# Performance work log

Measured on AMD Instinct MI355X. Metric: run time of the kernel, lower is better.

Reference implementation:

```python
import jax, jax.numpy as jnp
from jax import lax

D_MODEL = 1024
BATCH = 16
SEQ = 256
DEPTH = 4
DEC_BATCH = 4
DEC_SEQ = 2048
PAST_LEN = 512

GRID_W = 64
HEAD_DIM = 64
N_Q_HEADS = 8
N_KV_HEADS = 2
Q_PER_KV = N_Q_HEADS // N_KV_HEADS
ATTN_W = N_Q_HEADS * HEAD_DIM
KV_W = N_KV_HEADS * HEAD_DIM
WINDOW = 128
BLOCK = 128
ATTN_SCALE = 0.125
ROPE_THETA = 10000.0
NEG = -1e30
RWKV_HEADS = 4
RWKV_W = RWKV_HEADS * HEAD_DIM
DECAY_RANK = 64
ICLR_RANK = 64
GATE_RANK = 128
SHIFT_WIDTH = 3
DECAY_SCALE = 0.6065306597126334
GN_EPS = 64e-5
RWKV_IN_W = 3 * RWKV_W + GATE_RANK + 2 * DECAY_RANK + 2 * ICLR_RANK
RWKV_SPLITS = (RWKV_W, 2 * RWKV_W, 3 * RWKV_W, 3 * RWKV_W + GATE_RANK,
               3 * RWKV_W + GATE_RANK + 2 * DECAY_RANK)
FNET_GROUPS = 4
FNET_W = FNET_GROUPS * HEAD_DIM
MIX_W = ATTN_W + RWKV_W + FNET_W
IN_W = ATTN_W + 2 * KV_W + RWKV_IN_W + FNET_W
IN_SPLITS = (ATTN_W, ATTN_W + KV_W, ATTN_W + 2 * KV_W, ATTN_W + 2 * KV_W + RWKV_IN_W)
D_FF = -(-8 * D_MODEL // (3 * 256)) * 256
RMS_EPS = 1e-6


def rmsnorm(x, g):
    xf = x.astype(jnp.float32)
    y = xf * lax.rsqrt(jnp.mean(xf * xf, axis=-1, keepdims=True) + RMS_EPS)
    return (y * g.astype(jnp.float32)).astype(x.dtype)


def modulate(h, shift, scale):
    return h * (1.0 + scale) + shift


def axial_rope(x):
    T = x.shape[1]
    n_rows = T // GRID_W
    row = jnp.repeat(jnp.arange(n_rows), GRID_W)
    col = jnp.tile(jnp.arange(GRID_W), n_rows)
    half = HEAD_DIM // 2
    quarter = half // 2
    inv = ROPE_THETA ** (-jnp.arange(quarter, dtype=jnp.float32) / quarter)

    def rot(xh, pos):
        ang = pos.astype(jnp.float32)[:, None] * inv[None, :]
        cos = jnp.cos(ang)[None, :, None, :]
        sin = jnp.sin(ang)[None, :, None, :]
        x1, x2 = xh[..., :quarter], xh[..., quarter:]
        return jnp.concatenate([x1 * cos - x2 * sin, x2 * cos + x1 * sin], axis=-1)

    xf = x.astype(jnp.float32)
    out = jnp.concatenate([rot(xf[..., :half], row), rot(xf[..., half:], col)], axis=-1)
    return out.astype(x.dtype)


def softmax_with_sink(s, sink):
    sk = sink.astype(jnp.float32).reshape(N_KV_HEADS, Q_PER_KV, 1, 1)
    m = jnp.maximum(jnp.max(s, axis=-1, keepdims=True), sk)
    e = jnp.exp(s - m)
    return e / (jnp.sum(e, axis=-1, keepdims=True) + jnp.exp(sk - m))


def context_attention(q, k, v, sink):
    B, C = q.shape[:2]
    nqb = C // BLOCK
    qb = jnp.moveaxis(q.reshape(B, nqb, BLOCK, N_KV_HEADS, Q_PER_KV, HEAD_DIM), 1, 0)
    kf = k.astype(jnp.float32)
    vf = v.astype(jnp.float32)

    def one_block(qblk):
        s = jnp.einsum('bqkgd,bckd->bkgqc', qblk.astype(jnp.float32), kf) * ATTN_SCALE
        p = softmax_with_sink(s, sink)
        return jnp.einsum('bkgqc,bckd->bqkgd', p, vf)

    o = lax.map(one_block, qb)
    return jnp.moveaxis(o, 0, 1).reshape(B, C, ATTN_W).astype(q.dtype)


def latent_attention(q, k, v, k_ctx, v_ctx, sink):
    B, T = q.shape[:2]
    nb = T // BLOCK
    qb = q.reshape(B, nb, BLOCK, N_KV_HEADS, Q_PER_KV, HEAD_DIM).astype(jnp.float32)
    pad = ((0, 0), (BLOCK, BLOCK), (0, 0), (0, 0))
    kp = jnp.pad(k, pad).reshape(B, nb + 2, BLOCK, N_KV_HEADS, HEAD_DIM)
    vp = jnp.pad(v, pad).reshape(B, nb + 2, BLOCK, N_KV_HEADS, HEAD_DIM)
    kband = jnp.concatenate([kp[:, :-2], kp[:, 1:-1], kp[:, 2:]], axis=2).astype(jnp.float32)
    vband = jnp.concatenate([vp[:, :-2], vp[:, 1:-1], vp[:, 2:]], axis=2).astype(jnp.float32)
    s_lat = jnp.einsum('bnqkgd,bnskd->bnkgqs', qb, kband) * ATTN_SCALE
    s_ctx = jnp.einsum('bnqkgd,bckd->bnkgqc', qb, k_ctx.astype(jnp.float32)) * ATTN_SCALE
    qi = jnp.arange(BLOCK)[:, None]
    kj = jnp.arange(3 * BLOCK)[None, :]
    in_window = jnp.abs(kj - BLOCK - qi) <= WINDOW
    kpos = jnp.arange(nb)[:, None, None] * BLOCK - BLOCK + kj[None]
    mask = in_window[None] & (kpos >= 0) & (kpos < T)
    s_lat = jnp.where(mask[None, :, None, None], s_lat, NEG)
    p = softmax_with_sink(jnp.concatenate([s_lat, s_ctx], axis=-1), sink)
    o = (jnp.einsum('bnkgqs,bnskd->bnqkgd', p[..., :3 * BLOCK], vband)
         + jnp.einsum('bnkgqc,bckd->bnqkgd', p[..., 3 * BLOCK:], v_ctx.astype(jnp.float32)))
    return o.reshape(B, T, ATTN_W).astype(q.dtype)


def centred_shift(u, w):
    T = u.shape[1]
    half = SHIFT_WIDTH // 2
    up = jnp.pad(u, ((0, 0), (half, half), (0, 0)))
    return sum(up[:, j:j + T] * w[j] for j in range(SHIFT_WIDTH))


def rwkv_heads(t):
    return t.reshape(t.shape[:-1] + (RWKV_HEADS, HEAD_DIM))


def rwkv_scan(s0, r, w, k, v, kk, a, reverse):
    def step(S, inp):
        r_t, w_t, k_t, v_t, kk_t, a_t = inp
        S = (S * w_t[:, :, None, :]
             - jnp.einsum('bhvk,bhk->bhv', S, kk_t)[..., None] * (kk_t * a_t)[:, :, None, :]
             + v_t[..., None] * k_t[:, :, None, :])
        return S, jnp.einsum('bhvk,bhk->bhv', S, r_t)

    xs = tuple(jnp.moveaxis(t, 1, 0) for t in (r, w, k, v, kk, a))
    s_fin, ys = lax.scan(step, s0, xs, reverse=reverse)
    return s_fin, jnp.moveaxis(ys, 0, 1)


def rwkv_mix(u, s_fwd, s_bwd, p):
    B, T = u.shape[:2]
    u = centred_shift(u, p['rwkv_shift_w']).astype(jnp.float32)
    r, k, v, gd, wd, ad = jnp.split(u, RWKV_SPLITS, axis=-1)
    wd = wd.reshape(B, T, 2, DECAY_RANK)
    ad = ad.reshape(B, T, 2, ICLR_RANK)
    log_w = -DECAY_SCALE * jax.nn.sigmoid(
        p['rwkv_w0'] + jnp.einsum('btdr,drc->btdc', jnp.tanh(wd), p['rwkv_w_up']))
    a = jax.nn.sigmoid(p['rwkv_a0'] + jnp.einsum('btdr,drc->btdc', ad, p['rwkv_a_up']))
    g = jax.nn.sigmoid(gd) @ p['rwkv_g_up']
    r, k, v = rwkv_heads(r), rwkv_heads(k), rwkv_heads(v)
    kk = k * rwkv_heads(p['rwkv_k_k'])
    kk = kk * lax.rsqrt(jnp.sum(kk * kk, axis=-1, keepdims=True) + 1e-12)
    k_a = rwkv_heads(p['rwkv_k_a'])
    ys = []
    finals = []
    for d, (s0, rev) in enumerate(((s_fwd, False), (s_bwd, True))):
        a_d = rwkv_heads(a[:, :, d])
        k_d = k * (1.0 + (a_d - 1.0) * k_a)
        s_fin, y_d = rwkv_scan(s0.astype(jnp.float32), r, jnp.exp(rwkv_heads(log_w[:, :, d])),
                               k_d, v, kk, a_d, rev)
        ys.append(y_d)
        finals.append(s_fin)
    y = ys[0] + ys[1]
    mean = jnp.mean(y, axis=-1, keepdims=True)
    var = jnp.mean(jnp.square(y - mean), axis=-1, keepdims=True)
    y = ((y - mean) * lax.rsqrt(var + GN_EPS)).reshape(B, T, RWKV_W) * p['rwkv_ln_g'] + p['rwkv_ln_b']
    bonus = (jnp.sum(r * k * p['rwkv_r_k'], axis=-1, keepdims=True) * v).reshape(B, T, RWKV_W)
    return (y + bonus) * g, finals[0], finals[1]


def fourier_mix(u):
    B, T = u.shape[:2]
    z = u.astype(jnp.float32).reshape(B, T, FNET_GROUPS, HEAD_DIM)
    y = jnp.fft.fftn(z, axes=(1, 3), norm='ortho').real
    return y.reshape(B, T, FNET_W).astype(u.dtype)


def split_projection(h, w_in):
    B, T = h.shape[:2]
    q, k, v, u_rwkv, u_fnet = jnp.split(h @ w_in, IN_SPLITS, axis=-1)
    q = q.reshape(B, T, N_Q_HEADS, HEAD_DIM)
    k = k.reshape(B, T, N_KV_HEADS, HEAD_DIM)
    v = v.reshape(B, T, N_KV_HEADS, HEAD_DIM)
    return q, k, v, u_rwkv, u_fnet


def merge_and_ffn(x, o_attn, o_rwkv, o_fnet, mod, p):
    _, _, g1, sh2, sc2, g2 = mod
    o = jnp.concatenate([o_attn.astype(x.dtype), o_rwkv.astype(x.dtype), o_fnet.astype(x.dtype)],
                        axis=-1) @ p['w_out']
    x = x + g1 * o
    h = modulate(rmsnorm(x, p['norm_ffn_g']), sh2, sc2)
    gt, up = jnp.split(h @ p['ffn_w_in'], 2, axis=-1)
    return x + g2 * ((jax.nn.silu(gt) * up) @ p['ffn_w_out'])


def context_layer(x, mod_vec, p):
    mod = jnp.split(mod_vec, 6, axis=-1)
    h = modulate(rmsnorm(x, p['norm_mix_g']), mod[0], mod[1])
    q, k, v, u_r, u_f = split_projection(h, p['w_in'])
    o_attn = context_attention(q, k, v, p['attn_sink'])
    s0 = jnp.zeros((x.shape[0], RWKV_HEADS, HEAD_DIM, HEAD_DIM), jnp.float32)
    o_rwkv, s_f, s_b = rwkv_mix(u_r, s0, s0, p)
    o_fnet = fourier_mix(u_f)
    x = merge_and_ffn(x, o_attn, o_rwkv, o_fnet, mod, p)
    return x, k, v, jnp.stack([s_f, s_b], axis=1)


def latent_layer(x, mod_vec, k_ctx, v_ctx, s_ctx, p):
    mod = jnp.split(mod_vec[:, None, :], 6, axis=-1)
    h = modulate(rmsnorm(x, p['norm_mix_g']), mod[0], mod[1])
    q, k, v, u_r, u_f = split_projection(h, p['w_in'])
    o_attn = latent_attention(axial_rope(q), axial_rope(k), v, k_ctx, v_ctx, p['attn_sink'])
    o_rwkv, _, _ = rwkv_mix(u_r, s_ctx[:, 0], s_ctx[:, 1], p)
    o_fnet = fourier_mix(u_f)
    return merge_and_ffn(x, o_attn, o_rwkv, o_fnet, mod, p)


def setup_inputs(seed: int = 0) -> dict:
    key = jax.random.key(seed)
    ks = jax.random.split(key, 28)

    def n(k, shape, s):
        return s * jax.random.normal(k, shape, jnp.float32)

    L = DEPTH
    return {
        'x_prompt': n(ks[0], (BATCH, SEQ, D_MODEL), 1.0),
        'x_sample': n(ks[1], (DEC_BATCH, DEC_SEQ, D_MODEL), 1.0),
        'cache_k': n(ks[2], (DEC_BATCH, L, PAST_LEN, N_KV_HEADS, HEAD_DIM), 1.0),
        'cache_v': n(ks[3], (DEC_BATCH, L, PAST_LEN, N_KV_HEADS, HEAD_DIM), 1.0),
        'state_rwkv': n(ks[4], (DEC_BATCH, L, 2, RWKV_HEADS, HEAD_DIM, HEAD_DIM), 0.5),
        'c': n(ks[5], (DEC_BATCH, D_MODEL), 1.0),
        'c_ctx': n(ks[6], (D_MODEL,), 1.0),
        'w_ada': n(ks[7], (L, D_MODEL, 6 * D_MODEL), 0.3 * D_MODEL ** -0.5),
        'b_ada': n(ks[8], (L, 6 * D_MODEL), 0.02),
        'norm_mix_g': 1.0 + n(ks[9], (L, D_MODEL), 0.05),
        'norm_ffn_g': 1.0 + n(ks[10], (L, D_MODEL), 0.05),
        'w_in': n(ks[11], (L, D_MODEL, IN_W), D_MODEL ** -0.5),
        'w_out': n(ks[12], (L, MIX_W, D_MODEL), MIX_W ** -0.5),
        'attn_sink': n(ks[13], (L, N_Q_HEADS), 0.5),
        'rwkv_shift_w': jnp.array([0.25, 0.5, 0.25], jnp.float32)[None, :, None]
# ... rest of the reference not shown
```

## Files before the change

kernel.hip:

```cpp
#include <hip/hip_runtime.h>
#include <hip/hip_cooperative_groups.h>
#include <cstdio>
#include <cstdint>
namespace cg = cooperative_groups;

#ifndef N_LAUNCH_MODE
#define N_LAUNCH_MODE 0
#endif

typedef _Float16 h16;
typedef _Float16 half8 __attribute__((ext_vector_type(8)));
typedef _Float16 half4 __attribute__((ext_vector_type(4)));
typedef float f32x16 __attribute__((ext_vector_type(16)));
typedef float f32x4 __attribute__((ext_vector_type(4)));
#define DI __device__ __forceinline__
#define MFMA16(a, b, c) __builtin_amdgcn_mfma_f32_32x32x16_f16((a), (b), (c), 0, 0, 0)

constexpr int DM = 1024, NTOK = 12288, NCTX = 4096, NL = 4, INW = 2176, DFF = 2816, RW = 256;
constexpr int SMEM_BYTES = 73728;
constexpr int NPH = 2 + NL * 10;

struct Params {
  const float *x_prompt, *x_sample, *cache_k, *cache_v, *state_rwkv, *c, *c_ctx, *w_ada, *b_ada, *norm_mix_g, *norm_ffn_g,
      *w_in, *w_out, *attn_sink, *shift_w, *w0, *w_up, *a0, *a_up, *g_up, *k_k, *k_a, *r_k, *ln_g, *ln_b, *ffn_w_in, *ffn_w_out, *norm_final_g;
// ... 115 lines not shown
#define DSR(dst, addr, off) asm volatile("ds_read_b128 %0, %1 offset:%2" : "=v"(dst) : "v"(addr), "n"(off))
#define COMPUTE(base) do { \
    f32x4 fa_[2], fb_[3], na_[2], nb_[3]; \
    { const unsigned ad_ = (base) + ((0 * 2 + h) ^ swz) * 16; DSR(fa_[0], ad_ + arow, 0); DSR(fa_[1], ad_ + arow, 4096); DSR(fb_[0], ad_ + brow, 16384); DSR(fb_[1], ad_ + brow, 20480); if (NTI == 3) DSR(fb_[2], ad_ + brow, 24576); } \
    _Pragma("unroll") for (int ks = 0; ks < 4; ++ks) { \
      if (ks < 3) { const unsigned ad_ = (base) + (((ks + 1) * 2 + h) ^ swz) * 16; DSR(na_[0], ad_ + arow, 0); DSR(na_[1], ad_ + arow, 4096); DSR(nb_[0], ad_ + brow, 16384); DSR(nb_[1], ad_ + brow, 20480); if (NTI == 3) DSR(nb_[2], ad_ + brow, 24576); \
                    if (NTI == 3) asm volatile("s_waitcnt lgkmcnt(5)" : "+v"(fa_[0]), "+v"(fa_[1]), "+v"(fb_[0]), "+v"(fb_[1]), "+v"(fb_[2])); \
                    else asm volatile("s_waitcnt lgkmcnt(4)" : "+v"(fa_[0]), "+v"(fa_[1]), "+v"(fb_[0]), "+v"(fb_[1])); } \
      else { if (NTI == 3) asm volatile("s_waitcnt lgkmcnt(0)" : "+v"(fa_[0]), "+v"(fa_[1]), "+v"(fb_[0]), "+v"(fb_[1]), "+v"(fb_[2])); \
             else asm volatile("s_waitcnt lgkmcnt(0)" : "+v"(fa_[0]), "+v"(fa_[1]), "+v"(fb_[0]), "+v"(fb_[1])); } \
      _Pragma("unroll") for (int fi_ = 0; fi_ < 2; ++fi_) _Pragma("unroll") for (int ti_ = 0; ti_ < NTI; ++ti_) \
        acc[fi_][ti_] = MFMA16(__builtin_bit_cast(half8, fa_[fi_]), __builtin_bit_cast(half8, fb_[ti_]), acc[fi_][ti_]); \
      fa_[0] = na_[0]; fa_[1] = na_[1]; fb_[0] = nb_[0]; fb_[1] = nb_[1]; if (NTI == 3) fb_[2] = nb_[2]; } } while (0)
  const unsigned s0 = (unsigned)(size_t)g_stage0, s1 = (unsigned)(size_t)g_stage1;
  const unsigned arow = (wf * 64 + r) * 128, brow = (wt * 32 * NTI + r) * 128;
  if (!pre_issued) STAGE(g_stage0, 0);
  asm volatile("s_waitcnt vmcnt(0)" ::: "memory");
  __syncthreads();
  for (int kt = 0; kt < nk; kt += 2) {
    if (kt + 1 < nk) STAGE(g_stage1, (kt + 1) << 6);
    COMPUTE(s0);
    asm volatile("s_waitcnt vmcnt(0)" ::: "memory");
    __syncthreads();
    if (kt + 1 >= nk) break;
    if (kt + 2 < nk) STAGE(g_stage0, (kt + 2) << 6);
    COMPUTE(s1);
    asm volatile("s_waitcnt vmcnt(0)" ::: "memory");
    __syncthreads();
  }
  if (Wn) {
    wp = Wn + (size_t)lrow * ldw + lc * 8;
    xp = Xn + (size_t)lrow * ldx + lc * 8;
    STAGE(g_stage0, 0);
  }
#undef STAGE
#undef COMPUTE
#undef LDSP
#undef DSR
}

template <int NTI>
DI void gemm_issue_next(const h16* Wn, int ldw, const h16* Xn, int ldx) {
  const int tid = tidx();
  const int lrow = tid >> 3, lc = (tid & 7) ^ ((tid >> 4) & 7);
  const h16* wp = Wn + (size_t)lrow * ldw + lc * 8;
  const h16* xp = Xn + (size_t)lrow * ldx + lc * 8;
  const size_t w32 = (size_t)32 * ldw, x32 = (size_t)32 * ldx;
#pragma unroll
  for (int i = 0; i < 4; ++i) __builtin_amdgcn_global_load_lds((const unsigned*)(wp + i * w32), (__attribute__((address_space(3))) unsigned*)(g_stage0 + tid * 16 + i * 4096), 16, 0, 0);
#pragma unroll
  for (int i = 0; i < 2 * NTI; ++i) __builtin_amdgcn_global_load_lds((const unsigned*)(xp + i * x32), (__attribute__((address_space(3))) unsigned*)(g_stage0 + 16384 + tid * 16 + i * 4096), 16, 0, 0);
}

template <int NTI>
DI void gemm_ring(const h16* W, int ldw, const h16* X, int ldx, int K, f32x16 (&acc)[2][NTI]) {
#pragma unroll
  for (int a = 0; a < 2; ++a)
#pragma unroll
    for (int b = 0; b < NTI; ++b)
#pragma unroll
      for (int i = 0; i < 16; ++i) acc[a][b][i] = 0.f;
  constexpr int SB = 8192 + 4096 * NTI;
  constexpr int NP = 2 + NTI;
  unsigned woff, xoff, a0, b0;
  {
    const int tid = tidx(), lane = tid & 63, wave = tid >> 6, r = lane & 31, h = lane >> 5;
    const int lrow = tid >> 2, lc = (tid & 3) ^ ((tid >> 4) & 3);
    woff = (unsigned)(lrow * ldw + lc * 8) * 2u;
    xoff = (unsigned)(lrow * ldx + lc * 8) * 2u;
    const unsigned off0 = ((unsigned)(h ^ ((r >> 2) & 3))) * 16u;
    a0 = (unsigned)(((wave >> 1) * 64 + r) * 64) + off0;
    b0 = 8192u + (unsigned)(((wave & 1) * 32 * NTI + r) * 64) + off0;
  }
  const char* Wb = (const char*)W; const char* Xb = (const char*)X;
  const unsigned w64 = (unsigned)(64 * ldw) * 2u, x64 = (unsigned)(64 * ldx) * 2u;
  const int nk = K >> 5;
#define LDSP(p) ((__attribute__((address_space(3))) unsigned*)(p))
#define BUFP(u) ((u) < 2 ? g_stage0 + (u) * SB : g_stage1 + ((u) - 2) * SB)
#define STAGE(u, j) do { const unsigned fill_ = (unsigned)tidx() * 16u; const unsigned kb_ = (unsigned)(j) << 6; \
    _Pragma("unroll") for (int i_ = 0; i_ < 2; ++i_) __builtin_amdgcn_global_load_lds((const unsigned*)(Wb + (woff + i_ * w64 + kb_)), LDSP(BUFP(u) + fill_ + i_ * 4096), 16, 0, 0); \
    _Pragma("unroll") for (int i_ = 0; i_ < NTI; ++i_) __builtin_amdgcn_global_load_lds((const unsigned*)(Xb + (xoff + i_ * x64 + kb_)), LDSP(BUFP(u) + 8192 + fill_ + i_ * 4096), 16, 0, 0); } while (0)
#define DSR(dst, addr, off) asm volatile("ds_read_b128 %0, %1 offset:%2" : "=v"(dst) : "v"(addr), "n"(off))
#define COMPUTE(u) do { const unsigned base_ = (unsigned)(size_t)BUFP(u); \
    _Pragma("unroll") for (int ks = 0; ks < 2; ++ks) { \
      f32x4 fa_[2], fb_[3]; \
      const unsigned aa_ = base_ + (ks ? (a0 ^ 32u) : a0), bb_ = base_ + (ks ? (b0 ^ 32u) : b0); \
      DSR(fa_[0], aa_, 0); DSR(fa_[1], aa_, 2048); DSR(fb_[0], bb_, 0); DSR(fb_[1], bb_, 2048); if (NTI == 3) DSR(fb_[2], bb_, 4096); \
      if (NTI == 3) asm volatile("s_waitcnt lgkmcnt(0)" : "+v"(fa_[0]), "+v"(fa_[1]), "+v"(fb_[0]), "+v"(fb_[1]), "+v"(fb_[2])); \
      else asm volatile("s_waitcnt lgkmcnt(0)" : "+v"(fa_[0]), "+v"(fa_[1]), "+v"(fb_[0]), "+v"(fb_[1])); \
      _Pragma("unroll") for (int fi_ = 0; fi_ < 2; ++fi_) _Pragma("unroll") for (int ti_ = 0; ti_ < NTI; ++ti_) \
        acc[fi_][ti_] = MFMA16(__builtin_bit_cast(half8, fa_[fi_]), __builtin_bit_cast(half8, fb_[ti_]), acc[fi_][ti_]); } } while (0)
#define WAITB(j) do { \
    if ((j) + 2 < nk) { if (NP == 5) asm volatile("s_waitcnt vmcnt(10)" ::: "memory"); else asm volatile("s_waitcnt vmcnt(8)" ::: "memory"); } \
    else if ((j) + 1 < nk) { if (NP == 5) asm volatile("s_waitcnt vmcnt(5)" ::: "memory"); else asm volatile("s_waitcnt vmcnt(4)" ::: "memory"); } \
    else asm volatile("s_waitcnt vmcnt(0)" ::: "memory"); \
    asm volatile("s_waitcnt lgkmcnt(0)" ::: "memory"); __builtin_amdgcn_s_barrier(); } while (0)
  __syncthreads();
  STAGE(0, 0); STAGE(1, 1); STAGE(2, 2);
  for (int kt = 0; kt < nk; kt += 4) {
    WAITB(kt);     if (kt + 3 < nk) STAGE(3, kt + 3); COMPUTE(0);
    WAITB(kt + 1); if (kt + 4 < nk) STAGE(0, kt + 4); COMPUTE(1);
    WAITB(kt + 2); if (kt + 5 < nk) STAGE(1, kt + 5); COMPUTE(2);
    WAITB(kt + 3); if (kt + 6 < nk) STAGE(2, kt + 6); COMPUTE(3);
  }
  __syncthreads();
#undef LDSP
#undef BUFP
#undef STAGE
#undef DSR
#undef COMPUTE
#undef WAITB
}

DI int srccol(int n, int mode) {
  if (mode == 0) return n;
  return ((n >> 7) * 64 + ((n >> 6) & 1) * 32 + (n & 31)) + ((n >> 5) & 1) * DFF;
}
struct TDesc { const float* src; h16* dst; int ld, K, n0, k0, mode; };
DI TDesc tdesc(KP p, int it) {
  constexpr int PER_L = 2936;
  const int l = it / PER_L; int idx = it - l * PER_L;
  TDesc d;
  if (idx < 544) { d.src = p.w_in + (size_t)l * DM * INW; d.ld = INW; d.dst = p.wt_in + (size_t)l * INW * DM; d.K = DM; d.n0 = (idx / 16) * 64; d.k0 = (idx % 16) * 64; d.mode = 0; }
  else if (idx < 800) { idx -= 544; d.src = p.w_out + (size_t)l * DM * DM; d.ld = DM; d.dst = p.wt_out + (size_t)l * DM * DM; d.K = DM; d.n0 = (idx / 16) * 64; d.k0 = (idx % 16) * 64; d.mode = 0; }
  else if (idx < 2208) { idx -= 800; d.src = p.ffn_w_in + (size_t)l * DM * 2 * DFF; d.ld = 2 * DFF; d.dst = p.wt_f1 + (size_t)l * 2 * DFF * DM; d.K = DM; d.n0 = (idx / 16) * 64; d.k0 = (idx % 16) * 64; d.mode = 1; }
  else if (idx < 2912) { idx -= 2208; d.src = p.ffn_w_out + (size_t)l * DFF * DM; d.ld = DM; d.dst = p.wt_f2 + (size_t)l * DM * DFF; d.K = DFF; d.n0 = (idx / 44) * 64; d.k0 = (idx % 44) * 64; d.mode = 0; }
  else if (idx < 2920) { idx -= 2912; const int dd = idx / 4; d.src = p.w_up + (size_t)(l * 2 + dd) * 64 * RW; d.ld = RW; d.dst = p.wt_wup + (size_t)(l * 2 + dd) * RW * 64; d.K = 64; d.n0 = (idx % 4) * 64; d.k0 = 0; d.mode = 0; }
  else if (idx < 2928) { idx -= 2920; const int dd = idx / 4; d.src = p.a_up + (size_t)(l * 2 + dd) * 64 * RW; d.ld = RW; d.dst = p.wt_aup + (size_t)(l * 2 + dd) * RW * 64; d.K = 64; d.n0 = (idx % 4) * 64; d.k0 = 0; d.mode = 0; }
  else { idx -= 2928; d.src = p.g_up + (size_t)l * 128 * RW; d.ld = RW; d.dst = p.wt_gup + (size_t)l * RW * 128; d.K = 128; d.n0 = (idx / 2) * 64; d.k0 = (idx % 2) * 64; d.mode = 0; }
  return d;
}
DI void tt_load(const TDesc& d, float (&v)[16]) {
  const int tid = tidx(), j = tid & 63, kq = tid >> 6;
  const float* sp = d.src + (size_t)(d.k0 + kq) * d.ld + srccol(d.n0 + j, d.mode);
#pragma unroll
  for (int i = 0; i < 16; ++i) v[i] = sp[(size_t)(i * 4) * d.ld];
}
DI void tt_store(const TDesc& d, const float (&v)[16], char* smem) {
  float* t = (float*)smem;
  const int tid = tidx(), j = tid & 63, kq = tid >> 6;
#pragma unroll
  for (int i = 0; i < 16; ++i) t[j * 65 + i * 4 + kq] = v[i];
  __syncthreads();
  const int row = tid >> 2, seg = tid & 3;
  half8 v0, v1;
#pragma unroll
  for (int i = 0; i < 8; ++i) { v0[i] = (h16)t[row * 65 + seg * 16 + i]; v1[i] = (h16)t[row * 65 + seg * 16 + 8 + i]; }
  h16* dp = d.dst + (size_t)(d.n0 + row) * d.K + d.k0 + seg * 16;
  *(half8*)dp = v0; *(half8*)(dp + 8) = v1;
  __syncthreads();
}

DI void phase_prep(KP p, char* smem) {
  const int tid = tidx(), G = gridDim.x;
  {
    constexpr int TOTAL = NL * 2936;
    int it = blockIdx.x;
    if (it < TOTAL) {
      TDesc d = tdesc(p, it);
      float v[16];
      tt_load(d, v);
      for (;;) {
        const int nit = it + G;
        const bool has = nit < TOTAL;
        TDesc nd = d; float nv[16];
#pragma unroll
// ... 116 lines not shown
    const h16* wrow = (ffn ? p.wt_f1 + (size_t)l * 2 * DFF * DM : p.wt_in + (size_t)l * INW * DM) + (size_t)n * DM + lane * 16;
    const half8 w0 = *(const half8*)wrow, w1 = *(const half8*)(wrow + 8);
    float wv[16];
#pragma unroll
    for (int j = 0; j < 8; ++j) { wv[j] = (float)w0[j]; wv[8 + j] = (float)w1[j]; }
    float* dst = (ffn ? p.bias_f1 + (size_t)l * 5 * 2 * DFF : p.bias_in + (size_t)l * 5 * INW) + n;
#pragma unroll
    for (int sidx = 0; sidx < 5; ++sidx) {
      const float* sh = p.mod + ((size_t)l * 5 + sidx) * 6144 + (ffn ? 3 * 1024 : 0) + lane * 16;
      float d = 0.f;
#pragma unroll
      for (int q = 0; q < 4; ++q) { const f32x4 sv = *(const f32x4*)(sh + 4 * q); d += sv[0] * wv[4 * q] + sv[1] * wv[4 * q + 1] + sv[2] * wv[4 * q + 2] + sv[3] * wv[4 * q + 3]; }
      d = reduce64(d);
      if (lane == 0) dst[(size_t)sidx * (ffn ? 2 * DFF : INW)] = d;
    }
  }
}
DI void phase_final_norm(KP p) {
  const int lane = tidx() & 63, wave = tidx() >> 6;
  for (int tok = blockIdx.x * 4 + wave; tok < NTOK; tok += gridDim.x * 4) {
    float* xr = p.x + (size_t)tok * DM;
    f32x4 v[4]; float ss = 0.f;
#pragma unroll
    for (int i = 0; i < 4; ++i) { v[i] = *(const f32x4*)(xr + i * 256 + lane * 4); ss += v[i][0] * v[i][0] + v[i][1] * v[i][1] + v[i][2] * v[i][2] + v[i][3] * v[i][3]; }
    ss = reduce64(ss);
    const float rstd = rsqrtf(ss * (1.f / 1024.f) + 1e-6f);
#pragma unroll
    for (int i = 0; i < 4; ++i) {
      const int c = i * 256 + lane * 4;
      const f32x4 gv = *(const f32x4*)(p.norm_final_g + c);
      f32x4 o;
#pragma unroll
      for (int j = 0; j < 4; ++j) o[j] = v[i][j] * rstd * gv[j];
      *(f32x4*)(xr + c) = o;
    }
  }
}

DI bool xcd_tile(int k, int nft, int& tt, int& ft, int tpx = 12) {
  const int x = blockIdx.x & 7, j = blockIdx.x >> 3, J = gridDim.x >> 3;
  const int i = j + J * k;
  if (i >= tpx * nft) return false;
  tt = tpx * x + i % tpx; ft = i / tpx;
  return true;
}
DI void phase_inproj(KP p, int l, char* smem) {
  const int lane = tidx() & 63, wave = tidx() >> 6, wf = wave >> 1, wt = wave & 1, r = lane & 31, h = lane >> 5;
  const h16* W = p.wt_in + (size_t)l * INW * DM;
  int tt, ft, tt2 = 0, ft2 = 0;
  bool have = xcd_tile(0, 17, tt, ft), pre = false;
  for (int k = 0; have; ++k, tt = tt2, ft = ft2) {
    const bool have2 = xcd_tile(k + 1, 17, tt2, ft2);
    f32x16 acc[2][2];
    gemm_ring<2>(W + (size_t)ft * 128 * DM, DM, p.hm + (size_t)tt * 128 * DM, DM, DM, acc);
    pre = have2; have = have2;
    int msv[2]; float rq[2];
#pragma unroll
    for (int ti = 0; ti < 2; ++ti) {
      const int tok_ = tt * 128 + wt * 64 + ti * 32 + r;
      int sq_, T_, t_; tokinfo(tok_, sq_, T_, t_, msv[ti]);
      rq[ti] = p.ssq[(size_t)l * NTOK + tok_];
    }
    const bool uni = __all((msv[0] == msv[1]) && (msv[0] == __builtin_amdgcn_readfirstlane(msv[0])));
    f32x4 bi[2][4];
#pragma unroll
    for (int fi = 0; fi < 2; ++fi)
#pragma unroll
      for (int g = 0; g < 4; ++g) bi[fi][g] = *(const f32x4*)(p.bias_in + ((size_t)l * 5 + msv[0]) * INW + ft * 128 + wf * 64 + fi * 32 + 4 * h + 8 * g);
    asm volatile("" ::: "memory");

#pragma unroll
    for (int fi = 0; fi < 2; ++fi)
#pragma unroll
      for (int ti = 0; ti < 2; ++ti) {
        const int nb = ft * 128 + wf * 64 + fi * 32;
        const int tok = tt * 128 + wt * 64 + ti * 32 + r;
        int seq0, T, t, ms; tokinfo(tok, seq0, T, t, ms);
        const bool lat = tok >= NCTX;
        f32x16 a = acc[fi][ti];
        {
          const float rstd = rsqrtf(rq[ti] * (1.f / 1024.f) + 1e-6f);
          const float* bp = p.bias_in + ((size_t)l * 5 + ms) * INW + nb + 4 * h;
#pragma unroll
          for (int g = 0; g < 4; ++g) { const f32x4 bv = uni ? bi[fi][g] : *(const f32x4*)(bp + 8 * g);
#pragma unroll
            for (int j = 0; j < 4; ++j) a[4 * g + j] = a[4 * g + j] * rstd + bv[j]; }
        }
        if (nb < 640) {
          if (lat) {
            const int pos = (nb & 32) ? (t & 63) : (t >> 6);
#pragma unroll
            for (int i = 0; i < 8; ++i) {
              const int q = (i & 3) + 8 * (i >> 2) + 4 * h;
              const float cs = p.rope[pos * 16 + q], sn = p.rope[1024 + pos * 16 + q];
              const float x1 = a[i], x2 = a[i + 8];
              a[i] = x1 * cs - x2 * sn; a[i + 8] = x2 * cs + x1 * sn;
            }
          }
          if (nb < 512) {
#pragma unroll
            for (int g = 0; g < 4; ++g)
              *(half4*)(p.qh + (size_t)tok * 512 + nb + 4 * h + 8 * g) = to_half4(a[4 * g] * 0.125f, a[4 * g + 1] * 0.125f, a[4 * g + 2] * 0.125f, a[4 * g + 3] * 0.125f);
          } else {
            const int kvh = (nb - 512) >> 6;
#pragma unroll
            for (int g = 0; g < 4; ++g) {
              *(half4*)(p.kh + ((size_t)kvh * NTOK + tok) * 64 + (nb & 63) + 4 * h + 8 * g) = to_half4(a[4 * g], a[4 * g + 1], a[4 * g + 2], a[4 * g + 3]);
              if (!lat) {
                f32x4 o = {a[4 * g], a[4 * g + 1], a[4 * g + 2], a[4 * g + 3]};
                *(f32x4*)(p.out_k + (((size_t)(tok >> 8) * NL + l) * 256 + t) * 128 + (nb - 512) + 4 * h + 8 * g) = o;
              }
            }
          }
        } else if (nb < 768) {
          const int c0 = nb - 640;
#pragma unroll
          for (int g = 0; g < 4; ++g) {
#pragma unroll
            for (int j = 0; j < 4; ++j) p.vt[(size_t)seq0 * 128 + (size_t)(c0 + 4 * h + 8 * g + j) * T + t] = (h16)a[4 * g + j];
            if (!lat) {
              f32x4 o = {a[4 * g], a[4 * g + 1], a[4 * g + 2], a[4 * g + 3]};
              *(f32x4*)(p.out_v + (((size_t)(tok >> 8) * NL + l) * 256 + t) * 128 + c0 + 4 * h + 8 * g) = o;
            }
          }
        } else if (nb < 1920) {
#pragma unroll
          for (int g = 0; g < 4; ++g) {
            f32x4 o = {a[4 * g], a[4 * g + 1], a[4 * g + 2], a[4 * g + 3]};
            *(f32x4*)(p.ur + (size_t)tok * 1152 + (nb - 768) + 4 * h + 8 * g) = o;
          }
        } else {
          const int c0 = nb - 1920;
#pragma unroll
          for (int g = 0; g < 4; ++g)
#pragma unroll
            for (int j = 0; j < 4; ++j) p.zt[(size_t)seq0 * 256 + (size_t)(c0 + 4 * h + 8 * g + j) * T + t] = (h16)a[4 * g + j];
        }
      }
  }
}

DI void phase_gemm_residual(KP p, int l, const h16* W, const h16* X, int K, int gate_idx, h16* xg_out, float* ssq_out, const float* ng, int nl, int sc_idx, char* smem) {
  const int lane = tidx() & 63, wave = tidx() >> 6, wf = wave >> 1, wt = wave & 1, r = lane & 31, h = lane >> 5;
  int tt, ft, tt2 = 0, ft2 = 0;
  bool have = xcd_tile(0, 8, tt, ft, 8), pre = false;
  for (int k = 0; have; ++k, tt = tt2, ft = ft2) {
    const bool have2 = xcd_tile(k + 1, 8, tt2, ft2, 8);
    f32x16 acc[2][3];
    gemm_ring<3>(W + (size_t)ft * 128 * K, K, X + (size_t)tt * 192 * K, K, K, acc);
    pre = have2; have = have2;
#pragma unroll
    for (int ti = 0; ti < 3; ++ti) {
      const int tok = tt * 192 + wt * 96 + ti * 32 + r;
      int seq0, T, t, ms; tokinfo(tok, seq0, T, t, ms);
      const float* gate = p.mod + ((size_t)l * 5 + ms) * 6144 + gate_idx * 1024;
      const float* nsc = p.mod + ((size_t)nl * 5 + ms) * 6144 + sc_idx * 1024;
      float ss = 0.f;
#pragma unroll
      for (int fi = 0; fi < 2; ++fi) {
        const int nb = ft * 128 + wf * 64 + fi * 32 + 4 * h;
#pragma unroll
        for (int g = 0; g < 4; ++g) {
          const int n = nb + 8 * g;
          const f32x4 gv = *(const f32x4*)(gate + n);
          f32x4* xp = (f32x4*)(p.x + (size_t)tok * DM + n);
          f32x4 xv = *xp;
#pragma unroll
          for (int j = 0; j < 4; ++j) xv[j] += gv[j] * acc[fi][ti][4 * g + j];
          *xp = xv;
          if (xg_out) {
            const f32x4 g2 = *(const f32x4*)(ng + n), s2 = *(const f32x4*)(nsc + n);
            ss += xv[0] * xv[0] + xv[1] * xv[1] + xv[2] * xv[2] + xv[3] * xv[3];
            *(half4*)(xg_out + (size_t)tok * DM + n) = to_half4(xv[0] * g2[0] * (1.f + s2[0]), xv[1] * g2[1] * (1.f + s2[1]), xv[2] * g2[2] * (1.f + s2[2]), xv[3] * g2[3] * (1.f + s2[3]));
          }
        }
      }
      if (xg_out) {
        ss += __shfl_xor(ss, 32, 64);
        if (h == 0) __hip_atomic_fetch_add(ssq_out + tok, ss, __ATOMIC_RELAXED, __HIP_MEMORY_SCOPE_AGENT);
      }
    }
  }
}

DI void phase_ffn_in(KP p, int l, char* smem) {
  const int lane = tidx() & 63, wave = tidx() >> 6, wf = wave >> 1, wt = wave & 1, r = lane & 31, h = lane >> 5;
  const h16* W = p.wt_f1 + (size_t)l * 2 * DFF * DM;
  int tt, ft, tt2 = 0, ft2 = 0;
  bool have = xcd_tile(0, 44, tt, ft, 8), pre = false;
  for (int k = 0; have; ++k, tt = tt2, ft = ft2) {
    const bool have2 = xcd_tile(k + 1, 44, tt2, ft2, 8);
    f32x16 acc[2][3];
    gemm_ring<3>(W + (size_t)ft * 128 * DM, DM, p.hm2 + (size_t)tt * 192 * DM, DM, DM, acc);
    pre = have2; have = have2;
    int msv[3]; float rstd[3];
#pragma unroll
    for (int ti = 0; ti < 3; ++ti) {
      const int tok = tt * 192 + wt * 96 + ti * 32 + r;
      int seq0, T, t; tokinfo(tok, seq0, T, t, msv[ti]);
      rstd[ti] = p.ssq[(size_t)(NL + l) * NTOK + tok];
    }
    const bool uni = __all((msv[0] == msv[1]) && (msv[1] == msv[2]) && (msv[0] == __builtin_amdgcn_readfirstlane(msv[0])));
    const float* bp0 = p.bias_f1 + ((size_t)l * 5 + msv[0]) * 2 * DFF + ft * 128 + wf * 64 + 4 * h;
    f32x4 bg[4], bu[4];
#pragma unroll
    for (int g = 0; g < 4; ++g) { bg[g] = *(const f32x4*)(bp0 + 8 * g); bu[g] = *(const f32x4*)(bp0 + 32 + 8 * g); }
    asm volatile("" ::: "memory");

    char* tw_ = g_stage1 + wave * 7680;
#pragma unroll
    for (int ti = 0; ti < 3; ++ti) {
      const float rs = rsqrtf(rstd[ti] * (1.f / 1024.f) + 1e-6f);
      if (!uni) {
        const float* bp = p.bias_f1 + ((size_t)l * 5 + msv[ti]) * 2 * DFF + ft * 128 + wf * 64 + 4 * h;
#pragma unroll
        for (int g = 0; g < 4; ++g) { bg[g] = *(const f32x4*)(bp + 8 * g); bu[g] = *(const f32x4*)(bp + 32 + 8 * g); }
      }
#pragma unroll
      for (int g = 0; g < 4; ++g) {
        float o[4];
#pragma unroll
        for (int j = 0; j < 4; ++j) { const float gt = acc[0][ti][4 * g + j] * rs + bg[g][j], up = acc[1][ti][4 * g + j] * rs + bu[g][j]; o[j] = gt * sigmoidf_(gt) * up; }
        *(half4*)(tw_ + ti * 2560 + r * 80 + (4 * h + 8 * g) * 2) = to_half4(o[0], o[1], o[2], o[3]);
      }
    }
    asm volatile("" ::: "memory");
    __builtin_amdgcn_wave_barrier();
#pragma unroll
    for (int ti = 0; ti < 3; ++ti)
#pragma unroll
      for (int q = 0; q < 2; ++q) {
        const int tl = q * 16 + (lane >> 2), ch = lane & 3;
        const uint4 v = *(const uint4*)(tw_ + ti * 2560 + tl * 80 + ch * 16);
        *(uint4*)(p.act + (size_t)(tt * 192 + wt * 96 + ti * 32 + tl) * DFF + ft * 64 + wf * 32 + ch * 8) = v;
      }
    asm volatile("" ::: "memory");
    __builtin_amdgcn_wave_barrier();
  }
}

DI void attn_tiles(const h16* Kb, const h16* Vtb, int ldv, int kt_begin, int kt_end, bool masked, int q0, const half8 (&qf)[4],
                   float& m, float& lsum, f32x16& o0, f32x16& o1, int r, int h) {
  half8 kc0, kc1, kc2, kc3;
  {
    const h16* kp = Kb + (size_t)(kt_begin * 32 + r) * 64 + h * 8;
    kc0 = *(const half8*)kp; kc1 = *(const half8*)(kp + 16); kc2 = *(const half8*)(kp + 32); kc3 = *(const half8*)(kp + 48);
  }
  for (int kt = kt_begin; kt < kt_end; ++kt) {
    const int key0 = kt * 32;
    const h16* vp0 = Vtb + (size_t)r * ldv + key0 + 4 * h;
    const h16* vp1 = vp0 + (size_t)32 * ldv;
    const half4 v00l = *(const half4*)vp0, v00h = *(const half4*)(vp0 + 8), v01l = *(const half4*)(vp0 + 16), v01h = *(const half4*)(vp0 + 24);
    const half4 v10l = *(const half4*)vp1, v10h = *(const half4*)(vp1 + 8), v11l = *(const half4*)(vp1 + 16), v11h = *(const half4*)(vp1 + 24);
    half8 kn0 = kc0, kn1 = kc1, kn2 = kc2, kn3 = kc3;
    if (kt + 1 < kt_end) {
      const h16* kp = Kb + (size_t)(key0 + 32 + r) * 64 + h * 8;
      kn0 = *(const half8*)kp; kn1 = *(const half8*)(kp + 16); kn2 = *(const half8*)(kp + 32); kn3 = *(const half8*)(kp + 48);
    }
    asm volatile("" ::: "memory");
    f32x16 x;
#pragma unroll
// ... 96 lines not shown
  const float* sw = p.shift_w + (size_t)l * 3 * 1152;
  f32x4 sec[5];
#pragma unroll
  for (int i = 0; i < 5; ++i) {
    const int c = i * 256 + lane * 4;
    f32x4 o = {0.f, 0.f, 0.f, 0.f};
    if (i < 4 || lane < 32) {
      const f32x4 w1 = *(const f32x4*)(sw + 1152 + c);
      o = *(const f32x4*)(u + c) * w1;
      if (hp) o += *(const f32x4*)(u - 1152 + c) * *(const f32x4*)(sw + c);
      if (hn) o += *(const f32x4*)(u + 1152 + c) * *(const f32x4*)(sw + 2304 + c);
    }
    sec[i] = o;
  }
  const int c = lane * 4;
  const f32x4 r4 = sec[0], k4 = sec[1], v4 = sec[2];
  float* shp = p.sh + (size_t)tok * 768 + (lane >> 4) * 192 + (lane & 15) * 4;
  *(f32x4*)(shp + 64) = r4;
  *(f32x4*)(p.kx + (size_t)tok * RW + c) = k4;
  *(f32x4*)(shp + 128) = v4;
  const f32x4 kkw = *(const f32x4*)(p.k_k + l * RW + c);
  f32x4 kk = k4 * kkw;
  float ss = kk[0] * kk[0] + kk[1] * kk[1] + kk[2] * kk[2] + kk[3] * kk[3];
  ss = reduce16(ss);
  const float rn = rsqrtf(ss + 1e-12f);
  kk = kk * rn;
  *(f32x4*)shp = kk;
  const f32x4 rk = *(const f32x4*)(p.r_k + l * RW + c);
  float bs = r4[0] * k4[0] * rk[0] + r4[1] * k4[1] * rk[1] + r4[2] * k4[2] * rk[2] + r4[3] * k4[3] * rk[3];
  bs = reduce16(bs);
  if ((lane & 15) == 0) p.bonus[(size_t)tok * 4 + (lane >> 4)] = bs;
  if (lane < 32) {
    const f32x4 gd = sec[3];
    *(half4*)(p.sg + (size_t)tok * 128 + lane * 4) = to_half4(sigmoidf_(gd[0]), sigmoidf_(gd[1]), sigmoidf_(gd[2]), sigmoidf_(gd[3]));
    const f32x4 ad = sec[4];
    *(half4*)(p.ad + (size_t)tok * 128 + lane * 4) = to_half4(ad[0], ad[1], ad[2], ad[3]);
  } else {
    const f32x4 wd = sec[3];
    *(half4*)(p.tw + (size_t)tok * 128 + (lane - 32) * 4) = to_half4(tanhf(wd[0]), tanhf(wd[1]), tanhf(wd[2]), tanhf(wd[3]));
  }
}

DI int first_item(int off) { const int G = gridDim.x; return (int)((blockIdx.x + G - (off % G)) % G); }
DI void phase_mix_a(KP p, int l, char* smem) {
  const int lane = tidx() & 63, wave = tidx() >> 6, G = gridDim.x;
  for (int it = blockIdx.x; it < 768; it += G) {
    const int base = it * 16;
    for (int j = 0; j < 4; ++j) rwkv_prep_token(p, l, base + wave * 4 + j, lane);
  }
}

template <int KIND> DI void lowrank_tile(KP p, int l, int rem, char* smem) {
  const int lane = tidx() & 63, wave = tidx() >> 6, wf = wave >> 1, wt = wave & 1, r = lane & 31, h = lane >> 5;
  const size_t PL = (size_t)NTOK * RW;
  const int ft = rem & 1, tt = rem >> 1;
  const h16 *W, *X; constexpr int K = (KIND == 4) ? 128 : 64;
  if (KIND < 2) { W = p.wt_wup + (size_t)(l * 2 + KIND) * RW * 64; X = p.tw + KIND * 64; }
  else if (KIND < 4) { W = p.wt_aup + (size_t)(l * 2 + KIND - 2) * RW * 64; X = p.ad + (KIND - 2) * 64; }
  else { W = p.wt_gup + (size_t)l * RW * 128; X = p.sg; }
  f32x16 acc[2][2];
  gemm_mainloop<2>(W + (size_t)ft * 128 * K, K, X + (size_t)tt * 128 * 128, 128, K, smem, acc);
#pragma unroll
  for (int fi = 0; fi < 2; ++fi)
#pragma unroll
    for (int ti = 0; ti < 2; ++ti) {
      const int nb = ft * 128 + wf * 64 + fi * 32 + 4 * h;
      const int tok = tt * 128 + wt * 64 + ti * 32 + r;
#pragma unroll
      for (int g = 0; g < 4; ++g) {
        const int n = nb + 8 * g;
        const size_t off = (size_t)tok * RW + n;
        f32x4 a = {acc[fi][ti][4 * g], acc[fi][ti][4 * g + 1], acc[fi][ti][4 * g + 2], acc[fi][ti][4 * g + 3]};
        if (KIND < 2) {
          const f32x4 w0 = *(const f32x4*)(p.w0 + (l * 2 + KIND) * RW + n);
          f32x4 o;
#pragma unroll
          for (int j = 0; j < 4; ++j) o[j] = __expf(-0.6065306597126334f * sigmoidf_(w0[j] + a[j]));
          *(f32x4*)(p.dr + ((size_t)KIND * NTOK + tok) * 768 + (n >> 6) * 192 + (n & 63)) = o;
        } else if (KIND < 4) {
          constexpr int d = KIND - 2;
          const f32x4 a0 = *(const f32x4*)(p.a0 + (l * 2 + d) * RW + n);
          const f32x4 ka = *(const f32x4*)(p.k_a + l * RW + n);
          const f32x4 kk = *(const f32x4*)(p.sh + (size_t)tok * 768 + (n >> 6) * 192 + (n & 63));
          const f32x4 kx = *(const f32x4*)(p.kx + off);
          f32x4 ob, ok;
#pragma unroll
          for (int j = 0; j < 4; ++j) { const float av = sigmoidf_(a0[j] + a[j]); ob[j] = kk[j] * av; ok[j] = kx[j] * (1.f + (av - 1.f) * ka[j]); }
          float* drp = p.dr + ((size_t)d * NTOK + tok) * 768 + (n >> 6) * 192 + (n & 63);
          *(f32x4*)(drp + 64) = ob;
          *(f32x4*)(drp + 128) = ok;
        } else {
          *(f32x4*)(p.gg + off) = a;
        }
      }
    }
}
DI void fourierB_tile(KP p, int c, char* smem) {
  const int lane = tidx() & 63, wave = tidx() >> 6, wf = wave >> 1, wt = wave & 1, r = lane & 31, h = lane >> 5;
  const int g4 = c & 3, tt = c >> 2;
  f32x16 acc[2][2];
  gemm_mainloop<2>(p.cs64t, 128, p.pq + (size_t)tt * 128 * 512 + g4 * 128, 512, 128, smem, acc);
  if (wf == 0) {
#pragma unroll
    for (int fi = 0; fi < 2; ++fi)
#pragma unroll
      for (int ti = 0; ti < 2; ++ti) {
        const int n = fi * 32 + 4 * h;
        const int tok = tt * 128 + wt * 64 + ti * 32 + r;
        const float sc = (tok < NCTX) ? (1.f / 128.f) : 0.0027621358640099515f;
        h16* dst = p.hm + (size_t)tok * DM + 768 + g4 * 64 + n;
#pragma unroll
        for (int g = 0; g < 4; ++g)
          *(half4*)(dst + 8 * g) = to_half4(acc[fi][ti][4 * g] * sc, acc[fi][ti][4 * g + 1] * sc, acc[fi][ti][4 * g + 2] * sc, acc[fi][ti][4 * g + 3] * sc);
      }
  }
}
DI void phase_mix_b(KP p, int l, char* smem) {
  const int G = gridDim.x;
  for (int it = first_item(0); it < 192; it += G) lowrank_tile<0>(p, l, it, smem);
  for (int it = first_item(192); it < 192; it += G) lowrank_tile<1>(p, l, it, smem);
  for (int it = first_item(384); it < 192; it += G) lowrank_tile<2>(p, l, it, smem);
  for (int it = first_item(576); it < 192; it += G) lowrank_tile<3>(p, l, it, smem);
  for (int it = first_item(768); it < 192; it += G) lowrank_tile<4>(p, l, it, smem);
}

DI void scan_block_task(KP p, int l, bool lat, int unit, int quarter, char* smem) {
  const size_t PL = (size_t)NTOK * RW;
  const int tid = tidx(), lane = tid & 63, wave = tid >> 6;
  const int dir = unit & 1, hh = (unit >> 1) & 3, b = unit >> 3;
  const int T = lat ? 2048 : 256, tok0 = lat ? NCTX + b * 2048 : b * 256;
  const int rl = lane >> 4, cgp = lane & 15, row = quarter * 16 + wave * 4 + rl, col0 = cgp * 4;
  float* lds = (float*)smem;
  f32x4 S = {0.f, 0.f, 0.f, 0.f};
  if (lat) S = *(const f32x4*)(p.state_rwkv + ((((size_t)(b * NL + l) * 2 + dir) * 4 + hh) * 64 + row) * 64 + col0);
  const float* gbase = p.dr;
  const int sh_off = (int)(p.sh - p.dr);
  const int nch = T >> 3;
  const int tstep = dir ? -1 : 1, tfirst = tok0 + (dir ? T - 1 : 0);
  int goff[3];
#pragma unroll
  for (int i = 0; i < 3; ++i) {
    const int idx = i * 256 + tid, st = idx / 96, within = idx - st * 96;
    goff[i] = tstep * st * 768 + ((within < 48) ? sh_off + hh * 192 + within * 4 : dir * NTOK * 768 + hh * 192 + (within - 48) * 4);
  }
  f32x4 pf[4][3];
  auto issue = [&](f32x4 (&q)[3], int ch) {
    const int cc = (ch < nch) ? ch : nch - 1;
// ... 211 lines not shown
```

Measured before the change: 3.818 ms.

## Replace ring GEMM with prefetching mainloop and stage low-rank epilogue through LDS

The big projection GEMMs drop the 4-stage ring pipeline in favour of gemm_mainloop, which takes a prefetch flag and issues the next tile's first K-slice loads during the current tile's epilogue, overlapping tile transitions. The low-rank RWKV epilogue now transposes accumulators through a per-wave LDS buffer so each lane writes contiguous token rows, which coalesces the global stores. The trade is a shallower in-loop pipeline than the ring, plus extra LDS traffic and wave barriers in the epilogue.

```diff
diff --git a/kernel.hip b/kernel.hip
--- a/kernel.hip
+++ b/kernel.hip
@@ -191,66 +191,6 @@
   for (int i = 0; i < 2 * NTI; ++i) __builtin_amdgcn_global_load_lds((const unsigned*)(xp + i * x32), (__attribute__((address_space(3))) unsigned*)(g_stage0 + 16384 + tid * 16 + i * 4096), 16, 0, 0);
 }
 
-template <int NTI>
-DI void gemm_ring(const h16* W, int ldw, const h16* X, int ldx, int K, f32x16 (&acc)[2][NTI]) {
-#pragma unroll
-  for (int a = 0; a < 2; ++a)
-#pragma unroll
-    for (int b = 0; b < NTI; ++b)
-#pragma unroll
-      for (int i = 0; i < 16; ++i) acc[a][b][i] = 0.f;
-  constexpr int SB = 8192 + 4096 * NTI;
-  constexpr int NP = 2 + NTI;
-  unsigned woff, xoff, a0, b0;
-  {
-    const int tid = tidx(), lane = tid & 63, wave = tid >> 6, r = lane & 31, h = lane >> 5;
-    const int lrow = tid >> 2, lc = (tid & 3) ^ ((tid >> 4) & 3);
-    woff = (unsigned)(lrow * ldw + lc * 8) * 2u;
-    xoff = (unsigned)(lrow * ldx + lc * 8) * 2u;
-    const unsigned off0 = ((unsigned)(h ^ ((r >> 2) & 3))) * 16u;
-    a0 = (unsigned)(((wave >> 1) * 64 + r) * 64) + off0;
-    b0 = 8192u + (unsigned)(((wave & 1) * 32 * NTI + r) * 64) + off0;
-  }
-  const char* Wb = (const char*)W; const char* Xb = (const char*)X;
-  const unsigned w64 = (unsigned)(64 * ldw) * 2u, x64 = (unsigned)(64 * ldx) * 2u;
-  const int nk = K >> 5;
-#define LDSP(p) ((__attribute__((address_space(3))) unsigned*)(p))
-#define BUFP(u) ((u) < 2 ? g_stage0 + (u) * SB : g_stage1 + ((u) - 2) * SB)
-#define STAGE(u, j) do { const unsigned fill_ = (unsigned)tidx() * 16u; const unsigned kb_ = (unsigned)(j) << 6; \
-    _Pragma("unroll") for (int i_ = 0; i_ < 2; ++i_) __builtin_amdgcn_global_load_lds((const unsigned*)(Wb + (woff + i_ * w64 + kb_)), LDSP(BUFP(u) + fill_ + i_ * 4096), 16, 0, 0); \
-    _Pragma("unroll") for (int i_ = 0; i_ < NTI; ++i_) __builtin_amdgcn_global_load_lds((const unsigned*)(Xb + (xoff + i_ * x64 + kb_)), LDSP(BUFP(u) + 8192 + fill_ + i_ * 4096), 16, 0, 0); } while (0)
-#define DSR(dst, addr, off) asm volatile("ds_read_b128 %0, %1 offset:%2" : "=v"(dst) : "v"(addr), "n"(off))
-#define COMPUTE(u) do { const unsigned base_ = (unsigned)(size_t)BUFP(u); \
-    _Pragma("unroll") for (int ks = 0; ks < 2; ++ks) { \
-      f32x4 fa_[2], fb_[3]; \
-      const unsigned aa_ = base_ + (ks ? (a0 ^ 32u) : a0), bb_ = base_ + (ks ? (b0 ^ 32u) : b0); \
-      DSR(fa_[0], aa_, 0); DSR(fa_[1], aa_, 2048); DSR(fb_[0], bb_, 0); DSR(fb_[1], bb_, 2048); if (NTI == 3) DSR(fb_[2], bb_, 4096); \
-      if (NTI == 3) asm volatile("s_waitcnt lgkmcnt(0)" : "+v"(fa_[0]), "+v"(fa_[1]), "+v"(fb_[0]), "+v"(fb_[1]), "+v"(fb_[2])); \
-      else asm volatile("s_waitcnt lgkmcnt(0)" : "+v"(fa_[0]), "+v"(fa_[1]), "+v"(fb_[0]), "+v"(fb_[1])); \
-      _Pragma("unroll") for (int fi_ = 0; fi_ < 2; ++fi_) _Pragma("unroll") for (int ti_ = 0; ti_ < NTI; ++ti_) \
-        acc[fi_][ti_] = MFMA16(__builtin_bit_cast(half8, fa_[fi_]), __builtin_bit_cast(half8, fb_[ti_]), acc[fi_][ti_]); } } while (0)
-#define WAITB(j) do { \
-    if ((j) + 2 < nk) { if (NP == 5) asm volatile("s_waitcnt vmcnt(10)" ::: "memory"); else asm volatile("s_waitcnt vmcnt(8)" ::: "memory"); } \
-    else if ((j) + 1 < nk) { if (NP == 5) asm volatile("s_waitcnt vmcnt(5)" ::: "memory"); else asm volatile("s_waitcnt vmcnt(4)" ::: "memory"); } \
-    else asm volatile("s_waitcnt vmcnt(0)" ::: "memory"); \
-    asm volatile("s_waitcnt lgkmcnt(0)" ::: "memory"); __builtin_amdgcn_s_barrier(); } while (0)
-  __syncthreads();
-  STAGE(0, 0); STAGE(1, 1); STAGE(2, 2);
-  for (int kt = 0; kt < nk; kt += 4) {
-    WAITB(kt);     if (kt + 3 < nk) STAGE(3, kt + 3); COMPUTE(0);
-    WAITB(kt + 1); if (kt + 4 < nk) STAGE(0, kt + 4); COMPUTE(1);
-    WAITB(kt + 2); if (kt + 5 < nk) STAGE(1, kt + 5); COMPUTE(2);
-    WAITB(kt + 3); if (kt + 6 < nk) STAGE(2, kt + 6); COMPUTE(3);
-  }
-  __syncthreads();
-#undef LDSP
-#undef BUFP
-#undef STAGE
-#undef DSR
-#undef COMPUTE
-#undef WAITB
-}
-
 DI int srccol(int n, int mode) {
   if (mode == 0) return n;
   return ((n >> 7) * 64 + ((n >> 6) & 1) * 32 + (n & 31)) + ((n >> 5) & 1) * DFF;
@@ -473,7 +413,7 @@
   for (int k = 0; have; ++k, tt = tt2, ft = ft2) {
     const bool have2 = xcd_tile(k + 1, 17, tt2, ft2);
     f32x16 acc[2][2];
-    gemm_ring<2>(W + (size_t)ft * 128 * DM, DM, p.hm + (size_t)tt * 128 * DM, DM, DM, acc);
+    gemm_mainloop<2>(W + (size_t)ft * 128 * DM, DM, p.hm + (size_t)tt * 128 * DM, DM, DM, smem, acc, pre);
     pre = have2; have = have2;
     int msv[2]; float rq[2];
 #pragma unroll
@@ -489,7 +429,7 @@
 #pragma unroll
       for (int g = 0; g < 4; ++g) bi[fi][g] = *(const f32x4*)(p.bias_in + ((size_t)l * 5 + msv[0]) * INW + ft * 128 + wf * 64 + fi * 32 + 4 * h + 8 * g);
     asm volatile("" ::: "memory");
-
+    if (have2) gemm_issue_next<2>(W + (size_t)ft2 * 128 * DM, DM, p.hm + (size_t)tt2 * 128 * DM, DM);
 #pragma unroll
     for (int fi = 0; fi < 2; ++fi)
 #pragma unroll
@@ -568,7 +508,8 @@
   for (int k = 0; have; ++k, tt = tt2, ft = ft2) {
     const bool have2 = xcd_tile(k + 1, 8, tt2, ft2, 8);
     f32x16 acc[2][3];
-    gemm_ring<3>(W + (size_t)ft * 128 * K, K, X + (size_t)tt * 192 * K, K, K, acc);
+    gemm_mainloop<3>(W + (size_t)ft * 128 * K, K, X + (size_t)tt * 192 * K, K, K, smem, acc, pre,
+                     have2 ? W + (size_t)ft2 * 128 * K : (const h16*)nullptr, have2 ? X + (size_t)tt2 * 192 * K : (const h16*)nullptr);
     pre = have2; have = have2;
 #pragma unroll
     for (int ti = 0; ti < 3; ++ti) {
@@ -612,7 +553,7 @@
   for (int k = 0; have; ++k, tt = tt2, ft = ft2) {
     const bool have2 = xcd_tile(k + 1, 44, tt2, ft2, 8);
     f32x16 acc[2][3];
-    gemm_ring<3>(W + (size_t)ft * 128 * DM, DM, p.hm2 + (size_t)tt * 192 * DM, DM, DM, acc);
+    gemm_mainloop<3>(W + (size_t)ft * 128 * DM, DM, p.hm2 + (size_t)tt * 192 * DM, DM, DM, smem, acc, pre);
     pre = have2; have = have2;
     int msv[3]; float rstd[3];
 #pragma unroll
@@ -627,7 +568,7 @@
 #pragma unroll
     for (int g = 0; g < 4; ++g) { bg[g] = *(const f32x4*)(bp0 + 8 * g); bu[g] = *(const f32x4*)(bp0 + 32 + 8 * g); }
     asm volatile("" ::: "memory");
-
+    if (have2) gemm_issue_next<3>(W + (size_t)ft2 * 128 * DM, DM, p.hm2 + (size_t)tt2 * 192 * DM, DM);
     char* tw_ = g_stage1 + wave * 7680;
 #pragma unroll
     for (int ti = 0; ti < 3; ++ti) {
@@ -830,7 +771,6 @@
 
 template <int KIND> DI void lowrank_tile(KP p, int l, int rem, char* smem) {
   const int lane = tidx() & 63, wave = tidx() >> 6, wf = wave >> 1, wt = wave & 1, r = lane & 31, h = lane >> 5;
-  const size_t PL = (size_t)NTOK * RW;
   const int ft = rem & 1, tt = rem >> 1;
   const h16 *W, *X; constexpr int K = (KIND == 4) ? 128 : 64;
   if (KIND < 2) { W = p.wt_wup + (size_t)(l * 2 + KIND) * RW * 64; X = p.tw + KIND * 64; }
@@ -838,17 +778,26 @@
   else { W = p.wt_gup + (size_t)l * RW * 128; X = p.sg; }
   f32x16 acc[2][2];
   gemm_mainloop<2>(W + (size_t)ft * 128 * K, K, X + (size_t)tt * 128 * 128, 128, K, smem, acc);
+  char* tw_ = g_stage1 + wave * 9216;
 #pragma unroll
   for (int fi = 0; fi < 2; ++fi)
 #pragma unroll
     for (int ti = 0; ti < 2; ++ti) {
-      const int nb = ft * 128 + wf * 64 + fi * 32 + 4 * h;
-      const int tok = tt * 128 + wt * 64 + ti * 32 + r;
+      char* buf = tw_ + ((fi * 2 + ti) & 1) * 4608;
 #pragma unroll
       for (int g = 0; g < 4; ++g) {
-        const int n = nb + 8 * g;
+        f32x4 a = {acc[fi][ti][4 * g], acc[fi][ti][4 * g + 1], acc[fi][ti][4 * g + 2], acc[fi][ti][4 * g + 3]};
+        *(f32x4*)(buf + r * 144 + (4 * h + 8 * g) * 4) = a;
+      }
+      asm volatile("" ::: "memory");
+      __builtin_amdgcn_wave_barrier();
+      const int nb32 = ft * 128 + wf * 64 + fi * 32;
+#pragma unroll
+      for (int q = 0; q < 4; ++q) {
+        const int tl = q * 8 + (lane >> 3), ch = lane & 7;
+        const int tok = tt * 128 + wt * 64 + ti * 32 + tl, n = nb32 + ch * 4;
+        const f32x4 a = *(const f32x4*)(buf + tl * 144 + ch * 16);
         const size_t off = (size_t)tok * RW + n;
-        f32x4 a = {acc[fi][ti][4 * g], acc[fi][ti][4 * g + 1], acc[fi][ti][4 * g + 2], acc[fi][ti][4 * g + 3]};
         if (KIND < 2) {
           const f32x4 w0 = *(const f32x4*)(p.w0 + (l * 2 + KIND) * RW + n);
           f32x4 o;
@@ -871,6 +820,8 @@
           *(f32x4*)(p.gg + off) = a;
         }
       }
+      asm volatile("" ::: "memory");
+      __builtin_amdgcn_wave_barrier();
     }
 }
 DI void fourierB_tile(KP p, int c, char* smem) {
```

Result: faster. 3.603 ms (-5.6%).
